# Performance work log

Hardware: AMD Instinct MI355X
Metric: run time of the kernel (lower is better)

Reference implementation:

```python
"""Hybrid diffusion / flow-matching backbone: DEPTH layers of a parallel-branch trunk, run for
(i) a context pass over x_prompt and (ii) one denoising step over x_sample, sharing all weights.

Per layer (sandwich RMSNorm + adaLN modulation on both sub-layers):
  h   = RMSNorm_pre(x) * (1 + scale1) + shift1            (c for latents, learned c_ctx for context)
  one combined input projection h @ w_in -> [q | k | v | fourier | u,v | gate_a | gate_f | gate_c]
  A: 2-D neighbourhood attention (8 heads x 128): latent query -> min(8,ROWS) x 16 clamped grid
     window of latent keys + ALL context keys in one softmax, learned per-head 2-D relative bias
     on the window; context query -> all context keys (no position)
  B: Fourier mixing (4 channel groups x 128): Re(2-D DFT over (positions, group channels))
  C: chunked spatial gating (4 groups x 128): u * (W_s RMSNorm(v) + b) in chunks of 128 positions
  merge: sum_i sigmoid(gate_i) * (branch_i @ w_br_i)  (D_MODEL wide), then @ w_out
  x  += gate1 * RMSNorm_post(mixer)
  x  += gate2 * RMSNorm_post(squared-ReLU MLP(RMSNorm_pre(x) * (1 + scale2) + shift2))

Inputs:
  x_prompt (BATCH, SEQ, D_MODEL)               context tokens of new requests
  x_sample (DEC_BATCH, DEC_SEQ, D_MODEL)       noisy latent tokens (grid DEC_SEQ//GRID_W x GRID_W)
  cache_k, cache_v (DEC_BATCH, DEPTH, PAST_LEN, N_HEADS_A, HEAD_DIM)  cached context keys / values
  c (DEC_BATCH, D_MODEL), c_ctx (D_MODEL,)     conditioning vectors
  weights stacked with leading DEPTH dim
Output tuple:
  y_prompt    (BATCH, SEQ, D_MODEL)
  y_sample    (DEC_BATCH, DEC_SEQ, D_MODEL)
  new_cache_k (BATCH, DEPTH, SEQ, N_HEADS_A, HEAD_DIM)
  new_cache_v (BATCH, DEPTH, SEQ, N_HEADS_A, HEAD_DIM)
"""
import math, functools
import jax, jax.numpy as jnp
from jax import lax

D_MODEL = 2048
BATCH = 32
SEQ = 256
DEPTH = 4
DEC_BATCH = 2
DEC_SEQ = 1024
PAST_LEN = 512

GRID_W = 64
HEAD_DIM = 128
N_HEADS_A = 8
W_A = N_HEADS_A * HEAD_DIM
GROUP_DIM = 128
N_GROUPS_F = 4
W_F = N_GROUPS_F * GROUP_DIM
N_GROUPS_C = 4
W_C = N_GROUPS_C * GROUP_DIM
CHUNK = 128
MAX_WIN_R = 8
WIN_C = 16
QBLK = 128
D_FF = 4 * D_MODEL
N_MOD = 6
IN_WIDTH = 3 * W_A + W_F + 2 * W_C + 3 * D_MODEL
RMS_EPS = 1e-6


def _rmsnorm(x, g):
    x32 = x.astype(jnp.float32)
    y = x32 * lax.rsqrt(jnp.mean(x32 * x32, axis=-1, keepdims=True) + RMS_EPS)
    return (y * g.astype(jnp.float32)).astype(x.dtype)


def _context_attention(q, k, v):
    B, S, H, hd = q.shape
    scale = 1.0 / math.sqrt(hd)
    qb = q.reshape(B, S // QBLK, QBLK, H, hd).transpose(1, 0, 2, 3, 4)

    def one_block(qi):
        s = jnp.einsum('bqhd,bkhd->bhqk', qi, k).astype(jnp.float32) * scale
        p = jax.nn.softmax(s, axis=-1).astype(v.dtype)
        return jnp.einsum('bhqk,bkhd->bqhd', p, v)

    o = lax.map(one_block, qb)
    return o.transpose(1, 0, 2, 3, 4).reshape(B, S, H * hd)


def _neighbourhood_attention(q, k, v, ck, cv, rpb):
    B, N, H, hd = q.shape
    rows = N // GRID_W
    win_r = min(MAX_WIN_R, rows)
    scale = 1.0 / math.sqrt(hd)
    r = jnp.arange(rows)
    r_start = jnp.clip(r - win_r // 2, 0, rows - win_r)
    row_idx = r_start[:, None] + jnp.arange(win_r)[None, :]
    qc = jnp.arange(GRID_W)
    c_start = jnp.clip(qc - WIN_C // 2, 0, GRID_W - WIN_C)
    kc = jnp.arange(GRID_W)
    col_valid = (kc[None, :] >= c_start[:, None]) & (kc[None, :] < c_start[:, None] + WIN_C)
    dr = row_idx - r[:, None] + (MAX_WIN_R - 1)
    dc = jnp.clip(kc[None, :] - qc[:, None], -(WIN_C - 1), WIN_C - 1) + (WIN_C - 1)
    bias = rpb[:, dr[:, None, :, None], dc[None, :, None, :]]
    bias = bias.transpose(1, 2, 0, 3, 4).astype(jnp.float32)

    qg = q.reshape(B, rows, GRID_W, H, hd)
    kg = k.reshape(B, rows, GRID_W, H, hd)
    vg = v.reshape(B, rows, GRID_W, H, hd)
    k_rows = kg[:, row_idx]
    v_rows = vg[:, row_idx]

    s_lat = jnp.einsum('brqhd,brikhd->brqhik', qg, k_rows).astype(jnp.float32) * scale + bias[None]
    s_lat = jnp.where(col_valid[None, None, :, None, None, :], s_lat, -jnp.inf)
    s_ctx = jnp.einsum('brqhd,blhd->brqhl', qg, ck).astype(jnp.float32) * scale
    n_lat = win_r * GRID_W
    s = jnp.concatenate([s_lat.reshape(B, rows, GRID_W, H, n_lat), s_ctx], axis=-1)
    p = jax.nn.softmax(s, axis=-1).astype(v.dtype)
    p_lat = p[..., :n_lat].reshape(B, rows, GRID_W, H, win_r, GRID_W)
    p_ctx = p[..., n_lat:]
    o = (jnp.einsum('brqhik,brikhd->brqhd', p_lat, v_rows)
         + jnp.einsum('brqhl,blhd->brqhd', p_ctx, cv))
    return o.reshape(B, N, H * hd)


def _fourier_mix(f):
    B, N, _ = f.shape
    fg = f.reshape(B, N, N_GROUPS_F, GROUP_DIM).astype(jnp.float32)
    y = jnp.fft.fft2(fg, axes=(1, 3), norm='ortho').real
    return y.astype(f.dtype).reshape(B, N, W_F)


def _spatial_gating(uv, g_sgu, w_sp, b_sp):
    B, N, _ = uv.shape
    uv = jax.nn.gelu(uv, approximate=False)
    u, v = jnp.split(uv, 2, axis=-1)
    v = _rmsnorm(v.reshape(B, N, N_GROUPS_C, GROUP_DIM), g_sgu)
    vc = v.reshape(B, N // CHUNK, CHUNK, N_GROUPS_C, GROUP_DIM)
    s = jnp.einsum('gpq,bcqgd->bcpgd', w_sp, vc) + b_sp.T[:, :, None]
    return u * s.reshape(B, N, W_C)


def _layer(x, mod, attend, w_in, w_br_a, w_br_f, w_br_c, w_out, g_sgu, w_sp, b_sp,
           g_pre_mix, g_post_mix, g_pre_mlp, g_post_mlp, w1, w2):
    sh1, sc1, gt1, sh2, sc2, gt2 = jnp.split(mod, N_MOD, axis=-1)
    B, N, _ = x.shape
    h = _rmsnorm(x, g_pre_mix) * (1.0 + sc1) + sh1
    proj = h @ w_in
    splits = (W_A, 2 * W_A, 3 * W_A, 3 * W_A + W_F, 3 * W_A + W_F + 2 * W_C,
              3 * W_A + W_F + 2 * W_C + D_MODEL, 3 * W_A + W_F + 2 * W_C + 2 * D_MODEL)
    q, k, v, f, uv, ga, gf, gc = jnp.split(proj, splits, axis=-1)
    q = q.reshape(B, N, N_HEADS_A, HEAD_DIM)
    k = k.reshape(B, N, N_HEADS_A, HEAD_DIM)
    v = v.reshape(B, N, N_HEADS_A, HEAD_DIM)
    o_a = attend(q, k, v)
    o_f = _fourier_mix(f)
    o_c = _spatial_gating(uv, g_sgu, w_sp, b_sp)
    merged = (jax.nn.sigmoid(ga) * (o_a @ w_br_a)
              + jax.nn.sigmoid(gf) * (o_f @ w_br_f)
              + jax.nn.sigmoid(gc) * (o_c @ w_br_c))
    x = x + gt1 * _rmsnorm(merged @ w_out, g_post_mix)
    h = _rmsnorm(x, g_pre_mlp) * (1.0 + sc2) + sh2
    ff = jnp.square(jax.nn.relu(h @ w1)) @ w2
    x = x + gt2 * _rmsnorm(ff, g_post_mlp)
    return x, k, v


def setup_inputs(seed: int = 0) -> dict:
    key = jax.random.key(seed)
    ks = jax.random.split(key, 32)

    def nrm(k, shape, scale):
        return jax.random.normal(k, shape, jnp.float32) * scale

    def gain(k, shape):
        return 1.0 + 0.02 * jax.random.normal(k, shape, jnp.float32)

    return {
        "x_prompt": nrm(ks[0], (BATCH, SEQ, D_MODEL), 1.0),
        "x_sample": nrm(ks[1], (DEC_BATCH, DEC_SEQ, D_MODEL), 1.0),
        "cache_k": nrm(ks[2], (DEC_BATCH, DEPTH, PAST_LEN, N_HEADS_A, HEAD_DIM), 1.0),
        "cache_v": nrm(ks[3], (DEC_BATCH, DEPTH, PAST_LEN, N_HEADS_A, HEAD_DIM), 1.0),
        "c": nrm(ks[4], (DEC_BATCH, D_MODEL), 1.0),
        "c_ctx": nrm(ks[5], (D_MODEL,), 1.0),
        "w_ada": nrm(ks[6], (DEPTH, D_MODEL, N_MOD * D_MODEL), 0.5 * D_MODEL ** -0.5),
        "b_ada": nrm(ks[7], (DEPTH, N_MOD * D_MODEL), 0.02),
        "g_pre_mix": gain(ks[8], (DEPTH, D_MODEL)),
        "g_post_mix": gain(ks[9], (DEPTH, D_MODEL)),
        "g_pre_mlp": gain(ks[10], (DEPTH, D_MODEL)),
        "g_post_mlp": gain(ks[11], (DEPTH, D_MODEL)),
        "w_in": nrm(ks[12], (DEPTH, D_MODEL, IN_WIDTH), D_MODEL ** -0.5),
        "rpb": nrm(ks[13], (DEPTH, N_HEADS_A, 2 * MAX_WIN_R - 1, 2 * WIN_C - 1), 0.5),
        "g_sgu": gain(ks[14], (DEPTH, N_GROUPS_C, GROUP_DIM)),
        "w_spatial": nrm(ks[15], (DEPTH, N_GROUPS_C, CHUNK, CHUNK), CHUNK ** -0.5),
        "b_spatial": gain(ks[16], (DEPTH, N_GROUPS_C, CHUNK)),
        "w_br_a": nrm(ks[17], (DEPTH, W_A, D_MODEL), W_A ** -0.5),
        "w_br_f": nrm(ks[18], (DEPTH, W_F, D_MODEL), W_F ** -0.5),
        "w_br_c": nrm(ks[19], (DEPTH, W_C, D_MODEL), W_C ** -0.5),
        "w_out": nrm(ks[20], (DEPTH, D_MODEL, D_MODEL), D_MODEL ** -0.5),
        "w_mlp1": nrm(ks[21], (DEPTH, D_MODEL, D_FF), D_MODEL ** -0.5),
        "w_mlp2": nrm(ks[22], (DEPTH, D_FF, D_MODEL), D_FF ** -0.5),
    }


def reference(x_prompt, x_sample, cache_k, cache_v, c, c_ctx, w_ada, b_ada,
              g_pre_mix, g_post_mix, g_pre_mlp, g_post_mlp, w_in, rpb, g_sgu,
              w_spatial, b_spatial, w_br_a, w_br_f, w_br_c, w_out, w_mlp1, w_mlp2):
    y_p = x_prompt
    y_s = x_sample
    silu_ctx = jax.nn.silu(c_ctx)
    silu_c = jax.nn.silu(c)
    new_k, new_v = [], []
    for l in range(DEPTH):
        shared = (w_in[l], w_br_a[l], w_br_f[l], w_br_c[l], w_out[l], g_sgu[l],
                  w_spatial[l], b_spatial[l], g_pre_mix[l], g_post_mix[l],
                  g_pre_mlp[l], g_post_mlp[l], w_mlp1[l], w_mlp2[l])
        mod_ctx = silu_ctx @ w_ada[l] + b_ada[l]
        mod_lat = (silu_c @ w_ada[l] + b_ada[l])[:, None, :]
        y_p, k_l, v_l = _layer(y_p, mod_ctx, _context_attention, *shared)
        new_k.append(k_l)
        new_v.append(v_l)
        attend_lat = functools.partial(_neighbourhood_attention, ck=cache_k[:, l],
                                       cv=cache_v[:, l], rpb=rpb[l])
        y_s, _, _ = _layer(y_s, mod_lat, attend_lat, *shared)
    new_cache_k = jnp.stack(new_k, axis=1)
    new_cache_v = jnp.stack(new_v, axis=1)
    return (y_p, y_s, new_cache_k, new_cache_v)
```

## Files before the change

### kernel.hip

```cpp
#include <hip/hip_runtime.h>
#include <cstdio>
#include <cstdint>

#ifndef MK_PER_PHASE
#define MK_PER_PHASE 0
#endif

#define LAS __attribute__((address_space(3)))
#define GAS __attribute__((address_space(1)))
typedef unsigned short bf16_t;
typedef short bf16x8 __attribute__((ext_vector_type(8)));
typedef short s16x4 __attribute__((ext_vector_type(4)));
typedef float f32x2 __attribute__((ext_vector_type(2)));
typedef float f32x4 __attribute__((ext_vector_type(4)));
typedef float f32x16 __attribute__((ext_vector_type(16)));
typedef unsigned u32x2 __attribute__((ext_vector_type(2)));
typedef unsigned u32x4 __attribute__((ext_vector_type(4)));

constexpr int D = 2048, M_CTX = 8192, M_LAT = 2048, M = M_CTX + M_LAT, DEPTH = 4;
constexpr int IN_W = 10752, D_FF = 8192, LDF = D_FF + 0, P2W = 7680;
constexpr int P2_F = 0, P2_U = 512, P2_V = 1024, P2_GA = 1536, P2_GF = 3584, P2_GC = 5632;
constexpr int OB_A = 0, OB_F = 1024, OB_C = 1536;
constexpr float RMS_EPS = 1e-6f;
constexpr size_t OUT_YS = (size_t)M_CTX * D, OUT_CK = (size_t)M * D, OUT_CV = OUT_CK + (size_t)32 * 4 * 256 * 1024;

constexpr size_t MiB = 1u << 20;
constexpr size_t WS_CTL = 0, CTL_BYTES = MiB;
constexpr size_t SZ_WIN = (size_t)IN_W * D * 2, SZ_WSQ = (size_t)D * D * 2, SZ_W1 = (size_t)D_FF * D * 2, SZ_W2 = (size_t)D * LDF * 2;
constexpr size_t WS_WIN = CTL_BYTES;
constexpr size_t WS_WBR = WS_WIN + 4 * SZ_WIN;
constexpr size_t WS_WOUT = WS_WBR + 4 * SZ_WSQ;
constexpr size_t WS_W1 = WS_WOUT + 4 * SZ_WSQ;
constexpr size_t WS_W2 = WS_W1 + 4 * SZ_W1;
constexpr size_t WS_TW256 = WS_W2 + 4 * SZ_W2;
constexpr size_t WS_TW1024 = WS_TW256 + 256 * 512 * 2;
constexpr size_t WS_WF = WS_TW1024 + 1024 * 2048 * 2;
constexpr size_t WS_WSP = WS_WF + 1024 * 512 * 2;
constexpr size_t WS_CK = WS_WSP + 4 * 4 * 128 * 128 * 2;
constexpr size_t WS_CV = WS_CK + (size_t)2 * 4 * 512 * 1024 * 2;
constexpr size_t WS_MOD = WS_CV + (size_t)2 * 4 * 512 * 1024 * 2;
constexpr size_t WS_H = ((WS_MOD + 4 * 3 * 12288 * 4) + 4095) & ~(size_t)4095;
constexpr size_t WS_QKV = WS_H + (size_t)M * D * 2;
constexpr size_t WS_P2 = WS_QKV + (size_t)3 * M * 1024 * 2;
constexpr size_t WS_FF1 = WS_QKV;
constexpr size_t WS_TT = WS_P2 + (size_t)M * P2W * 2;
constexpr size_t WS_TTL = WS_TT + (size_t)32 * 4 * 128 * 512 * 2;
constexpr size_t WS_OBR = WS_TT + (size_t)M * 1024 * 2;
constexpr size_t WS_MRG = WS_OBR + (size_t)M * D * 2;
constexpr size_t WS_SLAB = WS_MRG + (size_t)M * D * 2;
constexpr size_t WS_MIXB = WS_SLAB + (size_t)4 * M_LAT * D * 4;
constexpr size_t WS_END = WS_MIXB + (size_t)M_CTX * D * 2;
static_assert((size_t)M * LDF * 2 <= (size_t)3 * M * 1024 * 2 + (size_t)M * P2W * 2, "FF1 overlay fits");
constexpr int CW_BAR = 4096;

constexpr int RING_BYTES = 131072, MISC_OFF = RING_BYTES + 320, LDS_BYTES = 147456;

#define LDS_WAIT() asm volatile("s_waitcnt lgkmcnt(0)" ::: "memory")
#define VM_WAIT() asm volatile("s_waitcnt vmcnt(0)" ::: "memory")

__device__ __forceinline__ unsigned cvt_pk_bf16(float lo, float hi) { unsigned r; asm volatile("v_cvt_pk_bf16_f32 %0, %1, %2" : "=v"(r) : "v"(lo), "v"(hi)); return r; }
__device__ __forceinline__ float bf2f(unsigned short h) { return __uint_as_float((unsigned)h << 16); }
__device__ __forceinline__ float bflo(unsigned w) { return __uint_as_float(w << 16); }
__device__ __forceinline__ float bfhi(unsigned w) { return __uint_as_float(w & 0xffff0000u); }
__device__ __forceinline__ float shx(float v, int o, int lane) { return __int_as_float(__builtin_amdgcn_ds_bpermute((lane ^ o) << 2, __float_as_int(v))); }
__device__ __forceinline__ float wave_sum(float v, int lane) {
#pragma unroll
    for (int o = 1; o < 64; o <<= 1) v += shx(v, o, lane);
    return v;
}

namespace pg8 {
constexpr int BM = 256, BK = 64, HALF = 128, HTB = HALF * BK * 2, STAGE_BYTES = 8 * HTB, NXCD = 8, WGM = 8;
__host__ __device__ __forceinline__ int lds_byte(int r, int c) { const int st = (r >> 4) * 2 + (c >> 5), rr = r & 15, cc = c & 31, ob = rr * 64 + cc * 2; return st * 1024 + (ob ^ (((ob >> 9) & 1) << 5)); }
__host__ __device__ __forceinline__ void stage_rc(int b, int& R, int& C) { const int st = b / 1024, sb = b % 1024, swz = sb ^ (((sb >> 9) & 1) << 5); R = (st >> 1) * 16 + swz / 64; C = (st & 1) * 32 + (swz % 64) / 2; }
__host__ __device__ __forceinline__ int perm32(int rho) { const int n = rho >> 4, i = rho & 15; return 8 * (i >> 2) + 4 * n + (i & 3); }

struct Unit { int pm, pn; const char* a; const char* b; int nt, aux; };
struct Dims { int lda, ldb, K; };

struct TileOrder {
    const char* A; const char* Bt; size_t tA, tB; int nM, nN, nwg, G, c, nt;
    __device__ __forceinline__ void init(const void* A_, size_t lda, const void* Bt_, size_t ldb, int M_, int N_, int K_, int G_, int c_) {
        A = (const char*)A_; Bt = (const char*)Bt_; tA = (size_t)BM * lda * 2; tB = (size_t)BM * ldb * 2; nM = M_ / BM; nN = N_ / BM; nwg = nM * nN; G = G_; c = c_; nt = K_ / BK; }
    __device__ __forceinline__ bool next(int i, Unit& u) const {
        const long L = (long)i * G + c; if (c < 0 || L >= nwg) return false;
        int wgid = (int)L; { const int q = nwg / NXCD, r = nwg % NXCD, xcd = wgid % NXCD, off = wgid / NXCD; wgid = (xcd < r ? xcd * (q + 1) : r * (q + 1) + (xcd - r) * q) + off; }
        const int nig = WGM * nN, gid = wgid / nig, fm = gid * WGM, gsz = (nM - fm) < WGM ? (nM - fm) : WGM;
        u.pm = fm + ((wgid % nig) % gsz); u.pn = (wgid % nig) / gsz; u.a = A + (size_t)u.pm * tA; u.b = Bt + (size_t)u.pn * tB; u.nt = nt; u.aux = 0; return true;
    }
};
struct BatchOrder {
    const char* A; const char* Bt; size_t tA, tB, bB; int nM, nN, nB, G, c, rt0, nt;
    __device__ __forceinline__ bool next(int i, Unit& u) const {
        const long L = (long)i * G + c; if (c < 0 || L >= (long)nB * nM * nN) return false;
        const int b = (int)L / (nM * nN), r = (int)L % (nM * nN), pm = r / nN, pn = r % nN;
        u.a = A + (size_t)pm * tA; u.b = Bt + (size_t)b * bB + (size_t)pn * tB; u.pm = rt0 + b * nM + pm; u.pn = pn; u.nt = nt; u.aux = 0; return true;
    }
};
template <int NSEG, int K1, int K2, int K3> struct BalOrder {
    const char* A; const char* Bt; size_t tA, tB; int c, ntq, rot;
    __device__ __forceinline__ bool next(int i, Unit& u) const {
        const int x = c & 7, s = c >> 3;
        if (i > NSEG) return false;
        int j = i + rot; if (j > NSEG) j -= NSEG + 1;
        if (j < NSEG) { const int k0 = j == 0 ? 0 : (j == 1 ? K1 : K2), k1 = j == 0 ? K1 : (j == 1 ? K2 : K3);
            const bool first = (rot == NSEG) ? (i == 1) : (i == 0);
            u.pm = 4 * x + (s >> 3); u.pn = s & 7; u.a = A + (size_t)u.pm * tA + (size_t)k0 * (BK * 2); u.b = Bt + (size_t)u.pn * tB + (size_t)k0 * (BK * 2); u.nt = k1 - k0; u.aux = j | (first ? 8 : 0); return true; }
        const int q = s & 3; u.pm = 32 + x; u.pn = s >> 2; u.a = A + (size_t)u.pm * tA + (size_t)q * ntq * (BK * 2); u.b = Bt + (size_t)u.pn * tB + (size_t)q * ntq * (BK * 2); u.nt = ntq; u.aux = 16 + q; return true;
    }
};

__device__ __forceinline__ f32x2 gelu_pk(f32x2 v) {
    const f32x2 av = __builtin_elementwise_abs(v), d = av * 0.2316418882f + 1.0f;
    f32x2 t; t.x = __builtin_amdgcn_rcpf(d.x); t.y = __builtin_amdgcn_rcpf(d.y);
    f32x2 q = t * 0.5307027145f + (-0.7265760135f); q = q * t + 0.7107068705f; q = q * t + (-0.142248368f); q = q * t + 0.127414796f; q = q * t;
    const f32x2 s = (v * v) * (-0.72134752044f);
    f32x2 e; e.x = __builtin_amdgcn_exp2f(s.x); e.y = __builtin_amdgcn_exp2f(s.y);
    const f32x2 m = v * (q * e), r = v - m;
    f32x2 o; o.x = v.x < 0.f ? m.x : r.x; o.y = v.y < 0.f ? m.y : r.y; return o;
}
__device__ __forceinline__ float sigmoidf_(float x) { return __builtin_amdgcn_rcpf(1.0f + __builtin_amdgcn_exp2f(-1.4426950408889634f * x)); }

typedef f32x4 Acc[2][2][4][2];
__device__ __forceinline__ u32x4 pack8(f32x4 v0, f32x4 v1) { u32x4 w; w.x = cvt_pk_bf16(v0[0], v0[1]); w.y = cvt_pk_bf16(v0[2], v0[3]); w.z = cvt_pk_bf16(v1[0], v1[1]); w.w = cvt_pk_bf16(v1[2], v1[3]); return w; }

struct EpiProj {
    static constexpr bool PERM = true;
    bf16_t* QKV; bf16_t* P2; float* ck; float* cv;
    __device__ __forceinline__ void operator()(const Acc& acc, const Unit& u, int wr, int wc, int fr, int fq) const {
        const int row0 = u.pm * BM + wr * 64 + fr, colw = wc * 32 + 8 * fq, pn = u.pn;
        if (pn < 12) {
            const int t = pn >> 2, cb = (pn & 3) * 256 + colw;
            bf16_t* base = QKV + (size_t)t * M * 1024 + cb;
            float* cbase = (t == 1 ? ck : cv) + cb;
// ... 478 lines not shown
        if (r < I_IN) { W = A->in[I_WIN] + (size_t)l * D * IN_W; N = IN_W; WT = (bf16_t*)(ws + WS_WIN + l * SZ_WIN); }
        else if ((r -= I_IN) < I_BA) { W = A->in[I_WBRA] + (size_t)l * 1024 * D; N = D; WT = (bf16_t*)(ws + WS_WBR + l * SZ_WSQ); }
        else if ((r -= I_BA) < I_BF) { W = A->in[I_WBRF] + (size_t)l * 512 * D; N = D; WT = (bf16_t*)(ws + WS_WBR + l * SZ_WSQ); koff = 1024; }
        else if ((r -= I_BF) < I_BC) { W = A->in[I_WBRC] + (size_t)l * 512 * D; N = D; WT = (bf16_t*)(ws + WS_WBR + l * SZ_WSQ); koff = 1536; }
        else if ((r -= I_BC) < I_OUT) { W = A->in[I_WOUT] + (size_t)l * D * D; N = D; WT = (bf16_t*)(ws + WS_WOUT + l * SZ_WSQ); }
        else if ((r -= I_OUT) < I_1) { W = A->in[I_W1] + (size_t)l * D * D_FF; N = D_FF; WT = (bf16_t*)(ws + WS_W1 + l * SZ_W1); }
        else { r -= I_1; W = A->in[I_W2] + (size_t)l * D_FF * D; N = D; WT = (bf16_t*)(ws + WS_W2 + l * SZ_W2); ldt = LDF; }
        tr_item(W, N, WT, ldt, koff, scr, r, F.lane);
    }
}
__device__ __forceinline__ void p0_tables(Frame& F) {
    refresh(F); KArgs A = kargs(); unsigned char* ws = A->ws;
    const int gt = F.bx * 512 + F.tid, GT = F.G * 512;
    bf16_t* tw256 = (bf16_t*)(ws + WS_TW256); bf16_t* tw1024 = (bf16_t*)(ws + WS_TW1024); bf16_t* wf = (bf16_t*)(ws + WS_WF);
    for (int i = gt; i < 256 * 512; i += GT) { const int k1 = i >> 9, cc = i & 511, n = cc & 255, ph = (k1 * n) & 255; const float a = (float)ph * (1.0f / 256.0f);
        tw256[i] = f2bf(cc < 256 ? __builtin_amdgcn_cosf(a) : -__builtin_amdgcn_sinf(a)); }
    for (int i = gt; i < 1024 * 2048; i += GT) { const int k1 = i >> 11, cc = i & 2047, n = cc & 1023, ph = (k1 * n) & 1023; const float a = (float)ph * (1.0f / 1024.0f);
        tw1024[i] = f2bf(cc < 1024 ? __builtin_amdgcn_cosf(a) : -__builtin_amdgcn_sinf(a)); }
    for (int i = gt; i < 1024 * 512; i += GT) { const int m = i >> 9, cc = i & 511, g = m >> 8, j = (m >> 7) & 1, k2 = m & 127, g2 = cc >> 7, n2 = cc & 127, ph = (k2 * n2) & 127; const float a = (float)ph * (1.0f / 128.0f);
        wf[i] = f2bf((g == g2) ? (j ? __builtin_amdgcn_sinf(a) : __builtin_amdgcn_cosf(a)) : 0.f); }
    { const f32x4* s = (const f32x4*)A->in[I_WSP]; u32x4* d = (u32x4*)(ws + WS_WSP);
      for (int i = gt; i < 4 * 4 * 128 * 128 / 8; i += GT) d[i] = pg8::pack8(s[2 * i], s[2 * i + 1]); }
    { const f32x4* s = (const f32x4*)A->in[I_CK]; u32x4* d = (u32x4*)(ws + WS_CK);
      for (int i = gt; i < 2 * 4 * 512 * 1024 / 8; i += GT) d[i] = pg8::pack8(s[2 * i], s[2 * i + 1]); }
    { const f32x4* s = (const f32x4*)A->in[I_CV]; u32x4* d = (u32x4*)(ws + WS_CV);
      for (int i = gt; i < 2 * 4 * 512 * 1024 / 8; i += GT) d[i] = pg8::pack8(s[2 * i], s[2 * i + 1]); }
}
__device__ __forceinline__ void p0_mod(Frame& F) {
    refresh(F); KArgs A = kargs();
    __syncthreads();
    LAS float* sv = (LAS float*)F.lds;
    LAS float* red = (LAS float*)(F.lds + 32768);
    { const float* cc = A->in[I_CCTX]; const float* c = A->in[I_C];
      for (int i = F.tid; i < 3 * D; i += 512) { const int v = i >> 11, k = i & 2047; const float x = v == 0 ? cc[k] : c[(v - 1) * D + k]; sv[i] = x * __builtin_amdgcn_rcpf(1.0f + __expf(-x)); } }
    __syncthreads();
    float* MOD = (float*)(A->ws + WS_MOD); const float* wada = A->in[I_WADA]; const float* bada = A->in[I_BADA];
    for (int item = F.bx; item < DEPTH * 192; item += F.G) {
        const int l = item / 192, j0 = (item % 192) * 64;
        const float* W = wada + (size_t)l * D * 12288 + j0 + (F.lane & 15) * 4;
        const int kbase = F.wave * 256 + (F.lane >> 4);
        f32x4 a0 = {0.f, 0.f, 0.f, 0.f}, a1 = a0, a2 = a0;
#pragma unroll 8
        for (int i = 0; i < 64; ++i) { const int k = kbase + 4 * i; const f32x4 w = *(const f32x4*)(W + (size_t)k * 12288);
            a0 += w * sv[k]; a1 += w * sv[D + k]; a2 += w * sv[2 * D + k]; }
#pragma unroll
        for (int e = 0; e < 4; ++e) { a0[e] += shx(a0[e], 16, F.lane); a0[e] += shx(a0[e], 32, F.lane); a1[e] += shx(a1[e], 16, F.lane); a1[e] += shx(a1[e], 32, F.lane); a2[e] += shx(a2[e], 16, F.lane); a2[e] += shx(a2[e], 32, F.lane); }
        if (F.lane < 16) { *(LAS f32x4*)(red + (F.wave * 3 + 0) * 64 + F.lane * 4) = a0; *(LAS f32x4*)(red + (F.wave * 3 + 1) * 64 + F.lane * 4) = a1; *(LAS f32x4*)(red + (F.wave * 3 + 2) * 64 + F.lane * 4) = a2; }
        __syncthreads();
        if (F.tid < 192) { const int v = F.tid >> 6, jj = F.tid & 63; float s = bada[l * 12288 + j0 + jj];
#pragma unroll
            for (int w = 0; w < 8; ++w) s += red[(w * 3 + v) * 64 + jj];
            MOD[(size_t)(l * 3 + v) * 12288 + j0 + jj] = s; }
        __syncthreads();
    }
}

__device__ __forceinline__ int mod_index(int m) { return m < M_CTX ? 0 : 1 + ((m - M_CTX) >> 10); }
__device__ __forceinline__ void load_row_f32(f32x4 (&v)[8], const float* row, int lane) {
#pragma unroll
    for (int j = 0; j < 4; ++j) { const f32x4* p = (const f32x4*)(row + 8 * (lane + 64 * j)); v[2 * j] = p[0]; v[2 * j + 1] = p[1]; }
}
__device__ __forceinline__ void store_row_f32(float* row, const f32x4 (&v)[8], int lane) {
#pragma unroll
    for (int j = 0; j < 4; ++j) { f32x4* p = (f32x4*)(row + 8 * (lane + 64 * j)); p[0] = v[2 * j]; p[1] = v[2 * j + 1]; }
}
__device__ __forceinline__ void norm_mod_store(const f32x4 (&v)[8], float rstd, const float* g, const float* sc, const float* sh, bf16_t* hrow, int lane) {
#pragma unroll
    for (int j = 0; j < 4; ++j) { const int c = 8 * (lane + 64 * j);
        f32x4 h[2];
#pragma unroll
        for (int e = 0; e < 2; ++e) { const f32x4 gg = *(const f32x4*)(g + c + 4 * e), s1 = *(const f32x4*)(sc + c + 4 * e), s0 = *(const f32x4*)(sh + c + 4 * e); h[e] = v[2 * j + e] * rstd * gg * (1.0f + s1) + s0; }
        *(u32x4*)(hrow + c) = pg8::pack8(h[0], h[1]); }
}
__device__ __forceinline__ float sumsq8(const f32x4 (&v)[8], int lane) {
    float s = 0.f;
#pragma unroll
    for (int j = 0; j < 8; ++j) s += (v[j][0] * v[j][0] + v[j][1] * v[j][1]) + (v[j][2] * v[j][2] + v[j][3] * v[j][3]);
    return wave_sum(s, lane);
}
__device__ __forceinline__ void p1_norm0(Frame& F) {
    refresh(F); KArgs A = kargs();
    const int gw = F.bx * 8 + F.wave, NGW = F.G * 8;
    const float* MOD = (const float*)(A->ws + WS_MOD); bf16_t* H = (bf16_t*)(A->ws + WS_H);
    const float* xp = A->in[I_XP]; const float* xs = A->in[I_XS]; const float* gpm = A->in[I_GPREMIX]; float* out = A->out;
    for (int m = gw; m < M; m += NGW) {
        const float* src = m < M_CTX ? xp + (size_t)m * D : xs + (size_t)(m - M_CTX) * D;
        f32x4 v[8]; load_row_f32(v, src, F.lane);
        const float rstd = __builtin_amdgcn_rsqf(sumsq8(v, F.lane) * (1.0f / D) + RMS_EPS);
        store_row_f32(out + (size_t)m * D, v, F.lane);
        const float* mv = MOD + (size_t)mod_index(m) * 12288;
        norm_mod_store(v, rstd, gpm, mv + 1 * D, mv + 0 * D, H + (size_t)m * D, F.lane);
    }
}
__device__ __forceinline__ void load_y(f32x4 (&y)[8], int m, const bf16_t* MIXB, const bf16_t* SLAB, int lane) {
    if (m < M_CTX) {
        const bf16_t* r = MIXB + (size_t)m * D;
#pragma unroll
        for (int j = 0; j < 4; ++j) { const u32x4 w = *(const u32x4*)(r + 8 * (lane + 64 * j));
            y[2 * j] = (f32x4){bflo(w.x), bfhi(w.x), bflo(w.y), bfhi(w.y)}; y[2 * j + 1] = (f32x4){bflo(w.z), bfhi(w.z), bflo(w.w), bfhi(w.w)}; }
    } else {
        const bf16_t* r = SLAB + (size_t)(m - M_CTX) * D;
        u32x4 w[4][4];
#pragma unroll
        for (int q = 0; q < 4; ++q)
#pragma unroll
            for (int j = 0; j < 4; ++j) w[q][j] = *(const u32x4*)(r + (size_t)q * M_LAT * D + 8 * (lane + 64 * j));
#pragma unroll
        for (int j = 0; j < 4; ++j) { f32x4 a = {0.f, 0.f, 0.f, 0.f}, b = a;
#pragma unroll
            for (int q = 0; q < 4; ++q) { const u32x4 v = w[q][j]; a = a + (f32x4){bflo(v.x), bfhi(v.x), bflo(v.y), bfhi(v.y)}; b = b + (f32x4){bflo(v.z), bfhi(v.z), bflo(v.w), bfhi(v.w)}; }
            y[2 * j] = a; y[2 * j + 1] = b; }
    }
}
__device__ __forceinline__ void thin_phase(Frame& F, int i_gpost, int l, int gate_off, int i_gnext, int ln, int sc_off, int sh_off) {
    refresh(F); KArgs A = kargs();
    const int gw = F.bx * 8 + F.wave, NGW = F.G * 8;
    bf16_t* H = (bf16_t*)(A->ws + WS_H); const bf16_t* MIXB = (const bf16_t*)(A->ws + WS_MIXB); const bf16_t* SLAB = (const bf16_t*)(A->ws + WS_SLAB); float* out = A->out;
    const float* g_post = A->in[i_gpost] + l * D; const float* modc = (const float*)(A->ws + WS_MOD) + (size_t)l * 3 * 12288;
    const float* g_next = i_gnext >= 0 ? A->in[i_gnext] + ln * D : nullptr; const float* modn = (const float*)(A->ws + WS_MOD) + (size_t)ln * 3 * 12288;
    f32x4 xa[8], ya[8], xb[8], yb[8];
    int m = gw;
    if (m < M) { load_row_f32(xa, out + (size_t)m * D, F.lane); load_y(ya, m, MIXB, SLAB, F.lane); }
#define THIN_ROW(X, Y, mm) do { const int mi = mod_index(mm); float* xr = out + (size_t)(mm) * D; \
        const float r1 = __builtin_amdgcn_rsqf(sumsq8(Y, F.lane) * (1.0f / D) + RMS_EPS); \
        const float* gt = modc + (size_t)mi * 12288 + gate_off; \
        _Pragma("unroll") for (int j = 0; j < 4; ++j) _Pragma("unroll") for (int e = 0; e < 2; ++e) { const int c = 8 * (F.lane + 64 * j) + 4 * e; \
            X[2 * j + e] = X[2 * j + e] + *(const f32x4*)(gt + c) * (Y[2 * j + e] * r1 * *(const f32x4*)(g_post + c)); } \
        store_row_f32(xr, X, F.lane); \
        if (g_next) { const float r2 = __builtin_amdgcn_rsqf(sumsq8(X, F.lane) * (1.0f / D) + RMS_EPS); const float* mv = modn + (size_t)mi * 12288; \
            norm_mod_store(X, r2, g_next, mv + sc_off, mv + sh_off, H + (size_t)(mm) * D, F.lane); } } while (0)
    while (m < M) {
        const int m1 = m + NGW;
        if (m1 < M) { load_row_f32(xb, out + (size_t)m1 * D, F.lane); load_y(yb, m1, MIXB, SLAB, F.lane); }
        THIN_ROW(xa, ya, m);
        if (m1 >= M) break;
        const int m2 = m1 + NGW;
        if (m2 < M) { load_row_f32(xa, out + (size_t)m2 * D, F.lane); load_y(ya, m2, MIXB, SLAB, F.lane); }
        THIN_ROW(xb, yb, m1);
        m = m2;
    }
#undef THIN_ROW
}
__device__ __forceinline__ void merge_latent(Frame& F) {
    refresh(F); KArgs A = kargs();
    const bf16_t* SLAB = (const bf16_t*)(A->ws + WS_SLAB); bf16_t* MRG = (bf16_t*)(A->ws + WS_MRG) + (size_t)M_CTX * D;
    for (int i = F.bx * 512 + F.tid; i < M_LAT * D / 8; i += F.G * 512) {
        f32x4 a = {0.f, 0.f, 0.f, 0.f}, b = a;
#pragma unroll
        for (int q = 0; q < 4; ++q) { const u32x4 v = ((const u32x4*)(SLAB + (size_t)q * M_LAT * D))[i]; a = a + (f32x4){bflo(v.x), bfhi(v.x), bflo(v.y), bfhi(v.y)}; b = b + (f32x4){bflo(v.z), bfhi(v.z), bflo(v.w), bfhi(v.w)}; }
        ((u32x4*)MRG)[i] = pg8::pack8(a, b);
    }
}

__device__ __forceinline__ void sg_unit(Frame& F, KArgs A, int l, int unit) {
    const int c = unit >> 2, g = unit & 3, row0 = c * 128;
    const bf16_t* P2 = (const bf16_t*)(A->ws + WS_P2); bf16_t* OBR = (bf16_t*)(A->ws + WS_OBR);
    LAS bf16_t* vT = (LAS bf16_t*)F.lds;
    {
        const int pos = F.tid >> 2, d0 = (F.tid & 3) * 32;
        const bf16_t* vp = P2 + (size_t)(row0 + pos) * P2W + P2_V + g * 128 + d0;
        u32x4 w[4];
#pragma unroll
        for (int i = 0; i < 4; ++i) w[i] = ((const u32x4*)vp)[i];
        float v[32];
#pragma unroll
        for (int i = 0; i < 4; ++i)
#pragma unroll
            for (int e = 0; e < 4; ++e) { v[i * 8 + e * 2] = bflo(w[i][e]); v[i * 8 + e * 2 + 1] = bfhi(w[i][e]); }
        float ss = 0.f;
#pragma unroll
        for (int i = 0; i < 32; ++i) ss += v[i] * v[i];
        ss += shx(ss, 1, F.lane); ss += shx(ss, 2, F.lane);
        const float rstd = __builtin_amdgcn_rsqf(ss * (1.0f / 128.0f) + RMS_EPS);
        const float* gs = A->in[I_GSGU] + (l * 4 + g) * 128 + d0;
#pragma unroll
        for (int i = 0; i < 32; ++i) vT[(d0 + i) * 136 + pos] = f2bf(v[i] * rstd * gs[i]);
    }
    __syncthreads();
    {
        const int fr = F.lane & 15, quad = F.lane >> 4, pcol = F.wave * 16 + fr;
        const bf16_t* wp = (const bf16_t*)(A->ws + WS_WSP) + ((size_t)(l * 4 + g) * 128 + pcol) * 128 + quad * 8;
        bf16x8 bfr[4];
#pragma unroll
        for (int kk = 0; kk < 4; ++kk) bfr[kk] = *(const bf16x8*)(wp + kk * 32);
        f32x4 acc[8];
#pragma unroll
        for (int dt = 0; dt < 8; ++dt) { acc[dt] = (f32x4){0.f, 0.f, 0.f, 0.f};
#pragma unroll
            for (int kk = 0; kk < 4; ++kk) { const bf16x8 afr = *(const LAS bf16x8*)(vT + (dt * 16 + fr) * 136 + kk * 32 + quad * 8);
                acc[dt] = __builtin_amdgcn_mfma_f32_16x16x32_bf16(afr, bfr[kk], acc[dt], 0, 0, 0); } }
        const float bias = A->in[I_BSP][(l * 4 + g) * 128 + pcol];
        const bf16_t* up = P2 + (size_t)(row0 + pcol) * P2W + P2_U + g * 128 + quad * 4;
        bf16_t* op = OBR + (size_t)(row0 + pcol) * D + OB_C + g * 128 + quad * 4;
#pragma unroll
        for (int dt = 0; dt < 8; ++dt) { const u32x2 uw = *(const u32x2*)(up + dt * 16);
            u32x2 o; o.x = cvt_pk_bf16(bflo(uw.x) * (acc[dt][0] + bias), bfhi(uw.x) * (acc[dt][1] + bias)); o.y = cvt_pk_bf16(bflo(uw.y) * (acc[dt][2] + bias), bfhi(uw.y) * (acc[dt][3] + bias));
            *(u32x2*)(op + dt * 16) = o; }
    }
    __syncthreads();
}

__global__ void __launch_bounds__(512, 2) fwd(Args args) {
    extern __shared__ __attribute__((aligned(16))) unsigned char lds[];
    Frame F;
    F.lds = (LAS unsigned char*)lds; F.ldsg = (char*)lds;
    refresh(F);
    volatile LAS unsigned* MISC = (volatile LAS unsigned*)(F.lds + MISC_OFF);
    for (int u = F.tid; u < (LDS_BYTES - RING_BYTES) / 4; u += 512) ((LAS unsigned*)(F.lds + RING_BYTES))[u] = 0u;
    __syncthreads();
    const int lo = args.ph_lo, hi = args.ph_hi;
    XcdBarrier bar; bar.bar = (unsigned*)(args.ws + WS_CTL) + CW_BAR; bar.x = 0; bar.st = nullptr;
    if (hi - lo > 1) bar = xcd_barrier_post((unsigned*)(args.ws + WS_CTL) + CW_BAR, MISC + 8);
#define IN(p) (lo <= (p) && (p) < hi)
#define SEAM(p) do { if ((p) + 1 < hi) { XcdBarrier b_ = bar; asm volatile("" : "+s"(b_.bar)); xcd_barrier(b_); } } while (0)

    if (IN(0)) { p0_weights(F); p0_tables(F); p0_mod(F); SEAM(0); }
    if (IN(1)) { p1_norm0(F); SEAM(1); }

    for (int l = 0; l < DEPTH; ++l) {
        const int pb = NPRE + l * NLP;
        if (pb + NLP <= lo || pb >= hi) continue;
        if (IN(pb + 0)) {
            refresh(F); KArgs A = kargs(); unsigned char* ws = A->ws;
            pg8::Dims g{D, D, D}; pg8::TileOrder S; S.init(ws + WS_H, D, ws + WS_WIN + l * SZ_WIN, D, M, IN_W, D, F.G, F.bx);
            pg8::EpiProj E{(bf16_t*)(ws + WS_QKV), (bf16_t*)(ws + WS_P2), A->out + OUT_CK + (size_t)l * 256 * 1024, A->out + OUT_CV + (size_t)l * 256 * 1024};
            pg8::gemm_phase<pg8::EpiProj, pg8::TileOrder, true>(F.lds, g, S, E);
            SEAM(pb + 0);
        }
        if (IN(pb + 1)) {
            refresh(F); KArgs A = kargs(); unsigned char* ws = A->ws;
            pg8::Dims g{512, P2W, 512}; pg8::TileOrder S; S.init(ws + WS_WF, 512, (bf16_t*)(ws + WS_P2) + P2_F, P2W, 1024, M, 512, F.G, F.bx);
            pg8::EpiTT E{(bf16_t*)(ws + WS_TT), (bf16_t*)(ws + WS_TTL)};
            pg8::gemm_phase<pg8::EpiTT, pg8::TileOrder, true>(F.lds, g, S, E);
            SEAM(pb + 1);
        }
        if (IN(pb + 2)) {
            {
                refresh(F); KArgs A = kargs(); unsigned char* ws = A->ws;
                pg8::Dims g{2048, 2048, 2048};
                pg8::BatchOrder S{(const char*)(ws + WS_TW1024), (const char*)(ws + WS_TTL), (size_t)256 * 2048 * 2, (size_t)256 * 2048 * 2, (size_t)512 * 2048 * 2, 4, 2, 2, F.G, F.bx < 16 ? F.bx : -1, 32, 32};
                pg8::EpiFour2 E{(bf16_t*)(ws + WS_OBR), 0.00276213586400995f};
                pg8::gemm_phase<pg8::EpiFour2, pg8::BatchOrder, true>(F.lds, g, S, E);
            }
            {
                refresh(F); KArgs A = kargs(); unsigned char* ws = A->ws;
                pg8::Dims g{512, 512, 512};
                pg8::BatchOrder S{(const char*)(ws + WS_TW256), (const char*)(ws + WS_TT), (size_t)256 * 512 * 2, (size_t)256 * 512 * 2, (size_t)512 * 512 * 2, 1, 2, 32, F.G, F.bx >= 192 ? F.bx - 192 : -1, 0, 8};
                pg8::EpiFour2 E{(bf16_t*)(ws + WS_OBR), 0.005524271728019903f};
                pg8::gemm_phase<pg8::EpiFour2, pg8::BatchOrder, true>(F.lds, g, S, E);
            }
            {
                refresh(F); KArgs A = kargs(); unsigned char* ws = A->ws;
                const bf16_t* QKV = (const bf16_t*)(ws + WS_QKV); bf16_t* OBR = (bf16_t*)(ws + WS_OBR);
                const int u0 = F.bx < 160 ? 2 * (F.bx - 80) : F.bx, nu = F.bx < 80 ? 0 : (F.bx < 160 ? 2 : 1);
                for (int k = 0; k < nu; ++k) {
                    const int u = u0 + k, b = u >> 3, h = u & 7;
                    const bf16_t* Qb = QKV + (size_t)(b * 256) * 1024 + h * 128;
                    __syncthreads();
                    att::body<false>(Qb, Qb + (size_t)M * 1024, Qb + (size_t)2 * M * 1024, 4, nullptr, nullptr, 4, OBR + (size_t)(b * 256) * D + OB_A + h * 128, F.ldsg, 0, 0);
                }
            }
            {
                refresh(F); KArgs A = kargs(); unsigned char* ws = A->ws;
                const bf16_t* QKV = (const bf16_t*)(ws + WS_QKV); bf16_t* OBR = (bf16_t*)(ws + WS_OBR);
                if (F.bx >= 16 && F.bx < 80) {
                    const int u = F.bx - 16, j = u & 3, h = (u >> 2) & 7, b = u >> 5;
                    const int kr0 = j == 0 ? 0 : (j == 1 ? 0 : (j == 2 ? 4 : 8)), nt0 = (j == 0 || j == 3) ? 8 : 12;
                    __syncthreads();
                    { const int t = fresh_tid(); if (t < 465) ((float*)(F.ldsg + att::OFF_RPB))[t] = A->in[I_RPB][(l * 8 + h) * 465 + t] * (1.0f / att::SCALE); }
                    __syncthreads();
                    const size_t r0 = (size_t)M_CTX + b * 1024;
                    const bf16_t* Qb = QKV + (r0 + 256 * j) * 1024 + h * 128;
                    const bf16_t* K0 = QKV + (size_t)M * 1024 + (r0 + kr0 * 64) * 1024 + h * 128;
                    const bf16_t* K1 = (const bf16_t*)(ws + WS_CK) + ((size_t)(b * 4 + l) * 512) * 1024 + h * 128;
                    const bf16_t* V1 = (const bf16_t*)(ws + WS_CV) + ((size_t)(b * 4 + l) * 512) * 1024 + h * 128;
                    att::body<true>(Qb, K0, K0 + (size_t)M * 1024, nt0, K1, V1, nt0 + 8, OBR + (r0 + 256 * j) * D + OB_A + h * 128, F.ldsg, kr0, 4 * j);
                }
                __syncthreads();
            }
            {
                refresh(F); KArgs A = kargs();
                const int u0 = F.bx < 160 ? 2 * (F.bx - 80) : 160 + 5 * (F.bx - 160), nu = F.bx < 80 ? 0 : (F.bx < 160 ? 2 : (F.bx < 192 ? 5 : 0));
                for (int k = 0; k < nu; ++k) sg_unit(F, A, l, u0 + k);
            }
            SEAM(pb + 2);
        }
        if (IN(pb + 3)) {
            refresh(F); KArgs A = kargs(); unsigned char* ws = A->ws;
            pg8::Dims g{D, D, D};
            typedef pg8::BalOrder<3, 16, 24, 32> BO3; BO3 S{(const char*)(ws + WS_OBR), (const char*)(ws + WS_WBR + l * SZ_WSQ), (size_t)256 * D * 2, (size_t)256 * D * 2, F.bx, 8, (F.bx >> 3) & 3};
            pg8::EpiBranch E{(const bf16_t*)(ws + WS_P2), (bf16_t*)(ws + WS_MRG), (bf16_t*)(ws + WS_SLAB)};
            pg8::gemm_phase<pg8::EpiBranch, BO3, true>(F.lds, g, S, E);
            SEAM(pb + 3);
        }
        if (IN(pb + 4)) { merge_latent(F); SEAM(pb + 4); }
        if (IN(pb + 5)) {
            refresh(F); KArgs A = kargs(); unsigned char* ws = A->ws;
            pg8::Dims g{D, D, D};
            typedef pg8::BalOrder<1, 32, 0, 0> BO1; BO1 S{(const char*)(ws + WS_MRG), (const char*)(ws + WS_WOUT + l * SZ_WSQ), (size_t)256 * D * 2, (size_t)256 * D * 2, F.bx, 8, (F.bx >> 3) & 1};
            pg8::EpiOut E{(bf16_t*)(ws + WS_MIXB), (bf16_t*)(ws + WS_SLAB)};
            pg8::gemm_phase<pg8::EpiOut, BO1, true>(F.lds, g, S, E);
            SEAM(pb + 5);
        }
        if (IN(pb + 6)) {
            thin_phase(F, I_GPOSTMIX, l, 2 * D, I_GPREMLP, l, 4 * D, 3 * D);
            SEAM(pb + 6);
        }
        if (IN(pb + 7)) {
            refresh(F); KArgs A = kargs(); unsigned char* ws = A->ws;
            pg8::Dims g{D, D, D}; pg8::TileOrder S; S.init(ws + WS_H, D, ws + WS_W1 + l * SZ_W1, D, M, D_FF, D, F.G, F.bx);
            pg8::EpiRelu2 E{(bf16_t*)(ws + WS_FF1), LDF}; pg8::gemm_phase<pg8::EpiRelu2, pg8::TileOrder, true>(F.lds, g, S, E);
            SEAM(pb + 7);
        }
        if (IN(pb + 8)) {
            refresh(F); KArgs A = kargs(); unsigned char* ws = A->ws;
            pg8::Dims g{LDF, LDF, D_FF};
            typedef pg8::BalOrder<1, 128, 0, 0> BO1; BO1 S{(const char*)(ws + WS_FF1), (const char*)(ws + WS_W2 + l * SZ_W2), (size_t)256 * LDF * 2, (size_t)256 * LDF * 2, F.bx, 32, (F.bx >> 3) & 1};
            pg8::EpiOut E{(bf16_t*)(ws + WS_MIXB), (bf16_t*)(ws + WS_SLAB)};
            pg8::gemm_phase<pg8::EpiOut, BO1, true>(F.lds, g, S, E);
            SEAM(pb + 8);
        }
        if (IN(pb + 9)) {
            const bool nx = l + 1 < DEPTH;
            thin_phase(F, I_GPOSTMLP, l, 5 * D, nx ? I_GPREMIX : -1, nx ? l + 1 : l, 1 * D, 0);
            SEAM(pb + 9);
        }
    }
#undef IN
#undef SEAM
}

extern "C" void kernel_launch(void* const* d_in, const int* in_sizes, int n_in, void* d_out, int out_size, void* d_ws, size_t ws_size, hipStream_t stream) {
    static int grid = 0;
    if (grid == 0) {
        if (n_in != 23 || out_size != (int)(OUT_CV + (size_t)32 * 4 * 256 * 1024) || ws_size < WS_END) {
            fprintf(stderr, "kernel_launch: shape mismatch: n_in %d out %d ws %zu (need %zu); nothing launched\n", n_in, out_size, ws_size, (size_t)WS_END); grid = -1; return; }
        int dev = 0, cus = 0, per_cu = 0;
        if (hipGetDevice(&dev) != hipSuccess || hipDeviceGetAttribute(&cus, hipDeviceAttributeMultiprocessorCount, dev) != hipSuccess) { fprintf(stderr, "kernel_launch: device query failed\n"); grid = -1; return; }
        if (hipFuncSetAttribute((const void*)fwd, hipFuncAttributeMaxDynamicSharedMemorySize, LDS_BYTES) != hipSuccess) { fprintf(stderr, "kernel_launch: hipFuncSetAttribute failed\n"); grid = -1; return; }
        if (hipOccupancyMaxActiveBlocksPerMultiprocessor(&per_cu, (const void*)fwd, 512, LDS_BYTES) != hipSuccess || per_cu < 1)
            fprintf(stderr, "kernel_launch: note: occupancy query reports %d workgroups per CU\n", per_cu);
        (void)hipGetLastError();
        if (cus != 256) { fprintf(stderr, "kernel_launch: built for a 256-CU device (got %d); nothing launched\n", cus); grid = -1; return; }
        grid = cus;
    }
    if (grid < 0) return;
    if (hipMemsetAsync((char*)d_ws + WS_CTL, 0, CTL_BYTES, stream) != hipSuccess) { fprintf(stderr, "kernel_launch: memset failed\n"); return; }
    Args a{};
    for (int i = 0; i < 23; ++i) a.in[i] = (const float*)d_in[i];
    a.out = (float*)d_out; a.ws = (unsigned char*)d_ws;
#if MK_PER_PHASE
    for (int p = 0; p < NPH; ++p) { a.ph_lo = p; a.ph_hi = p + 1; hipLaunchKernelGGL(fwd, dim3(grid), dim3(512), LDS_BYTES, stream, a); }
#else
    a.ph_lo = 0; a.ph_hi = NPH; hipLaunchKernelGGL(fwd, dim3(grid), dim3(512), LDS_BYTES, stream, a);
#endif
    const hipError_t le = hipPeekAtLastError();
    if (le != hipSuccess) fprintf(stderr, "kernel_launch: launch failed: %s\n", hipGetErrorName(le));
}
```

Before: 5.973 ms.

## Keep residual stream in bf16 workspace and stage modulation vectors in LDS

```diff
diff --git a/kernel.hip b/kernel.hip
--- a/kernel.hip
+++ b/kernel.hip
@@ -49,7 +49,8 @@
 constexpr size_t WS_MRG = WS_OBR + (size_t)M * D * 2;
 constexpr size_t WS_SLAB = WS_MRG + (size_t)M * D * 2;
 constexpr size_t WS_MIXB = WS_SLAB + (size_t)4 * M_LAT * D * 4;
-constexpr size_t WS_END = WS_MIXB + (size_t)M_CTX * D * 2;
+constexpr size_t WS_XB = WS_MIXB + (size_t)M_CTX * D * 2;
+constexpr size_t WS_END = WS_XB + (size_t)M * D * 2;
 static_assert((size_t)M * LDF * 2 <= (size_t)3 * M * 1024 * 2 + (size_t)M * P2W * 2, "FF1 overlay fits");
 constexpr int CW_BAR = 4096;
 
@@ -694,12 +695,11 @@
     refresh(F); KArgs A = kargs();
     const int gw = F.bx * 8 + F.wave, NGW = F.G * 8;
     const float* MOD = (const float*)(A->ws + WS_MOD); bf16_t* H = (bf16_t*)(A->ws + WS_H);
-    const float* xp = A->in[I_XP]; const float* xs = A->in[I_XS]; const float* gpm = A->in[I_GPREMIX]; float* out = A->out;
+    const float* xp = A->in[I_XP]; const float* xs = A->in[I_XS]; const float* gpm = A->in[I_GPREMIX];
     for (int m = gw; m < M; m += NGW) {
         const float* src = m < M_CTX ? xp + (size_t)m * D : xs + (size_t)(m - M_CTX) * D;
         f32x4 v[8]; load_row_f32(v, src, F.lane);
         const float rstd = __builtin_amdgcn_rsqf(sumsq8(v, F.lane) * (1.0f / D) + RMS_EPS);
-        store_row_f32(out + (size_t)m * D, v, F.lane);
         const float* mv = MOD + (size_t)mod_index(m) * 12288;
         norm_mod_store(v, rstd, gpm, mv + 1 * D, mv + 0 * D, H + (size_t)m * D, F.lane);
     }
@@ -724,34 +724,55 @@
             y[2 * j] = a; y[2 * j + 1] = b; }
     }
 }
-__device__ __forceinline__ void thin_phase(Frame& F, int i_gpost, int l, int gate_off, int i_gnext, int ln, int sc_off, int sh_off) {
+__device__ __forceinline__ void load_x(f32x4 (&x)[8], int m, bool from_input, const float* xp, const float* xs, const bf16_t* XB, int lane) {
+    if (from_input) load_row_f32(x, m < M_CTX ? xp + (size_t)m * D : xs + (size_t)(m - M_CTX) * D, lane);
+    else { const bf16_t* r = XB + (size_t)m * D;
+#pragma unroll
+        for (int j = 0; j < 4; ++j) { const u32x4 w = *(const u32x4*)(r + 8 * (lane + 64 * j));
+            x[2 * j] = (f32x4){bflo(w.x), bfhi(w.x), bflo(w.y), bfhi(w.y)}; x[2 * j + 1] = (f32x4){bflo(w.z), bfhi(w.z), bflo(w.w), bfhi(w.w)}; } }
+}
+__device__ __forceinline__ void thin_phase(Frame& F, int i_gpost, int l, int gate_off, int i_gnext, int ln, int sc_off, int sh_off, bool x_from_input, bool x_to_output) {
     refresh(F); KArgs A = kargs();
     const int gw = F.bx * 8 + F.wave, NGW = F.G * 8;
     bf16_t* H = (bf16_t*)(A->ws + WS_H); const bf16_t* MIXB = (const bf16_t*)(A->ws + WS_MIXB); const bf16_t* SLAB = (const bf16_t*)(A->ws + WS_SLAB); float* out = A->out;
-    const float* g_post = A->in[i_gpost] + l * D; const float* modc = (const float*)(A->ws + WS_MOD) + (size_t)l * 3 * 12288;
-    const float* g_next = i_gnext >= 0 ? A->in[i_gnext] + ln * D : nullptr; const float* modn = (const float*)(A->ws + WS_MOD) + (size_t)ln * 3 * 12288;
+    bf16_t* XB = (bf16_t*)(A->ws + WS_XB); const float* xp = A->in[I_XP]; const float* xs = A->in[I_XS];
+    const bool has_next = i_gnext >= 0;
+    LAS float* V = (LAS float*)F.lds;
+    {
+        const float* g_post = A->in[i_gpost] + l * D; const float* modc = (const float*)(A->ws + WS_MOD) + (size_t)l * 3 * 12288;
+        const float* g_next = has_next ? A->in[i_gnext] + ln * D : g_post; const float* modn = (const float*)(A->ws + WS_MOD) + (size_t)ln * 3 * 12288;
+        for (int i = F.tid; i < 3 * (D / 4); i += 512) { const int mi = i / (D / 4), c = (i % (D / 4)) * 4;
+            const f32x4 gp = *(const f32x4*)(g_post + c), gt = *(const f32x4*)(modc + (size_t)mi * 12288 + gate_off + c);
+            const f32x4 gn = *(const f32x4*)(g_next + c), sc = *(const f32x4*)(modn + (size_t)mi * 12288 + sc_off + c), sh = *(const f32x4*)(modn + (size_t)mi * 12288 + sh_off + c);
+            *(LAS f32x4*)(V + (mi * 3 + 0) * D + c) = gt * gp; *(LAS f32x4*)(V + (mi * 3 + 1) * D + c) = gn * (1.0f + sc); *(LAS f32x4*)(V + (mi * 3 + 2) * D + c) = sh; }
+        __syncthreads();
+    }
     f32x4 xa[8], ya[8], xb[8], yb[8];
     int m = gw;
-    if (m < M) { load_row_f32(xa, out + (size_t)m * D, F.lane); load_y(ya, m, MIXB, SLAB, F.lane); }
-#define THIN_ROW(X, Y, mm) do { const int mi = mod_index(mm); float* xr = out + (size_t)(mm) * D; \
+    if (m < M) { load_x(xa, m, x_from_input, xp, xs, XB, F.lane); load_y(ya, m, MIXB, SLAB, F.lane); }
+#define THIN_ROW(X, Y, mm) do { const LAS float* vv = V + mod_index(mm) * 3 * D; \
         const float r1 = __builtin_amdgcn_rsqf(sumsq8(Y, F.lane) * (1.0f / D) + RMS_EPS); \
-        const float* gt = modc + (size_t)mi * 12288 + gate_off; \
         _Pragma("unroll") for (int j = 0; j < 4; ++j) _Pragma("unroll") for (int e = 0; e < 2; ++e) { const int c = 8 * (F.lane + 64 * j) + 4 * e; \
-            X[2 * j + e] = X[2 * j + e] + *(const f32x4*)(gt + c) * (Y[2 * j + e] * r1 * *(const f32x4*)(g_post + c)); } \
-        store_row_f32(xr, X, F.lane); \
-        if (g_next) { const float r2 = __builtin_amdgcn_rsqf(sumsq8(X, F.lane) * (1.0f / D) + RMS_EPS); const float* mv = modn + (size_t)mi * 12288; \
-            norm_mod_store(X, r2, g_next, mv + sc_off, mv + sh_off, H + (size_t)(mm) * D, F.lane); } } while (0)
+            X[2 * j + e] = X[2 * j + e] + *(const LAS f32x4*)(vv + c) * (Y[2 * j + e] * r1); } \
+        if (x_to_output) store_row_f32(out + (size_t)(mm) * D, X, F.lane); \
+        else { bf16_t* xr = XB + (size_t)(mm) * D; _Pragma("unroll") for (int j = 0; j < 4; ++j) *(u32x4*)(xr + 8 * (F.lane + 64 * j)) = pg8::pack8(X[2 * j], X[2 * j + 1]); } \
+        if (has_next) { const float r2 = __builtin_amdgcn_rsqf(sumsq8(X, F.lane) * (1.0f / D) + RMS_EPS); bf16_t* hrow = H + (size_t)(mm) * D; \
+            _Pragma("unroll") for (int j = 0; j < 4; ++j) { const int c = 8 * (F.lane + 64 * j); \
+                const f32x4 h0 = X[2 * j] * r2 * *(const LAS f32x4*)(vv + D + c) + *(const LAS f32x4*)(vv + 2 * D + c); \
+                const f32x4 h1 = X[2 * j + 1] * r2 * *(const LAS f32x4*)(vv + D + c + 4) + *(const LAS f32x4*)(vv + 2 * D + c + 4); \
+                *(u32x4*)(hrow + c) = pg8::pack8(h0, h1); } } } while (0)
     while (m < M) {
         const int m1 = m + NGW;
-        if (m1 < M) { load_row_f32(xb, out + (size_t)m1 * D, F.lane); load_y(yb, m1, MIXB, SLAB, F.lane); }
+        if (m1 < M) { load_x(xb, m1, x_from_input, xp, xs, XB, F.lane); load_y(yb, m1, MIXB, SLAB, F.lane); }
         THIN_ROW(xa, ya, m);
         if (m1 >= M) break;
         const int m2 = m1 + NGW;
-        if (m2 < M) { load_row_f32(xa, out + (size_t)m2 * D, F.lane); load_y(ya, m2, MIXB, SLAB, F.lane); }
+        if (m2 < M) { load_x(xa, m2, x_from_input, xp, xs, XB, F.lane); load_y(ya, m2, MIXB, SLAB, F.lane); }
         THIN_ROW(xb, yb, m1);
         m = m2;
     }
 #undef THIN_ROW
+    __syncthreads();
 }
 __device__ __forceinline__ void merge_latent(Frame& F) {
     refresh(F); KArgs A = kargs();
@@ -915,7 +936,7 @@
             SEAM(pb + 5);
         }
         if (IN(pb + 6)) {
-            thin_phase(F, I_GPOSTMIX, l, 2 * D, I_GPREMLP, l, 4 * D, 3 * D);
+            thin_phase(F, I_GPOSTMIX, l, 2 * D, I_GPREMLP, l, 4 * D, 3 * D, l == 0, false);
             SEAM(pb + 6);
         }
         if (IN(pb + 7)) {
@@ -934,7 +955,7 @@
         }
         if (IN(pb + 9)) {
             const bool nx = l + 1 < DEPTH;
-            thin_phase(F, I_GPOSTMLP, l, 5 * D, nx ? I_GPREMIX : -1, nx ? l + 1 : l, 1 * D, 0);
+            thin_phase(F, I_GPOSTMLP, l, 5 * D, nx ? I_GPREMIX : -1, nx ? l + 1 : l, 1 * D, 0, false, !nx);
             SEAM(pb + 9);
         }
     }
```

Result: faster. 5.797 ms (-2.9%).
